# Performance work log

Hardware: AMD Instinct MI355X
Metric: run time of the kernel (lower is better)

## Reference

```python
"""Hybrid streaming-encoder residual block (1 layer) with two parallel token mixers.

h = adaLN(RMSNorm(x); c). One combined input projection of h feeds
  A) chunkwise-recurrent multi-scale retention (RetNet), chunk-causal;
  B) differential attention (two softmax maps per head, learned lambda), block-causal
     chunk mask, partial rotary (first quarter of each head dim, theta 500000);
plus a SiLU gate path per branch and two per-channel sigmoid merge gates.
Each branch is SiLU-gated, projected to D_MODEL, the two branches are merged
by their sigmoid gates, then one output projection, post-RMSNorm and an adaLN
gate before the residual add.

Inputs: x (BATCH, SEQ, D_MODEL) f32, c (BATCH, D_MODEL) f32,
        positions (BATCH, SEQ) int32, plus per-layer weights (leading DEPTH axis).
Output: (BATCH, SEQ, D_MODEL).
"""
import math
import jax, jax.numpy as jnp
from jax import lax
import numpy as np

D_MODEL = 1024
BATCH = 8
SEQ = 4096
DEPTH = 1

CHUNK = 64
RMS_EPS = 1e-6
GN_EPS = 1e-5
RET_HEAD_DIM = 256
RET_HEADS = D_MODEL // RET_HEAD_DIM
RET_WIDTH = RET_HEADS * RET_HEAD_DIM
RET_THETA = 10000.0
DIFF_HEAD_DIM = 64
DIFF_HEADS = D_MODEL // (2 * DIFF_HEAD_DIM)
DIFF_QK_WIDTH = 2 * DIFF_HEADS * DIFF_HEAD_DIM
DIFF_V_WIDTH = DIFF_HEADS * 2 * DIFF_HEAD_DIM
DIFF_ROT_DIM = DIFF_HEAD_DIM // 4
ROPE_THETA = 500000.0
Q_BLOCK = 128
SPLIT_SIZES = (RET_WIDTH, RET_WIDTH, RET_WIDTH, RET_WIDTH,
               DIFF_QK_WIDTH, DIFF_QK_WIDTH, DIFF_V_WIDTH, DIFF_V_WIDTH,
               D_MODEL, D_MODEL)
IN_WIDTH = sum(SPLIT_SIZES)
SPLIT_POINTS = tuple(int(s) for s in np.cumsum(SPLIT_SIZES)[:-1])


def rms_norm(x, g):
    xf = x.astype(jnp.float32)
    y = xf * lax.rsqrt(jnp.mean(xf * xf, axis=-1, keepdims=True) + RMS_EPS)
    return (y * g.astype(jnp.float32)).astype(x.dtype)


def rope(x, pos, rot_dim, theta):
    half = rot_dim // 2
    inv_freq = theta ** (-jnp.arange(half, dtype=jnp.float32) * 2.0 / rot_dim)
    ang = pos.astype(jnp.float32)[:, :, None] * inv_freq
    cos = jnp.cos(ang)[:, :, None, :].astype(x.dtype)
    sin = jnp.sin(ang)[:, :, None, :].astype(x.dtype)
    x1 = x[..., :half]
    x2 = x[..., half:rot_dim]
    return jnp.concatenate([x1 * cos - x2 * sin, x2 * cos + x1 * sin, x[..., rot_dim:]], axis=-1)


def retention(q, k, v, pos, norm_g):
    B, S, H, d = q.shape
    N = S // CHUNK
    f32 = jnp.float32
    q = rope(q.astype(f32), pos, d, RET_THETA)
    k = rope(k.astype(f32), pos, d, RET_THETA) * (d ** -0.5)
    v = v.astype(f32)
    log_gamma = jnp.log1p(-jnp.exp(jnp.linspace(math.log(1.0 / 32), math.log(1.0 / 512), H, dtype=f32)))
    idx = jnp.arange(CHUNK, dtype=f32)
    decay_intra = jnp.exp(jnp.abs(idx[:, None] - idx[None, :])[None] * log_gamma[:, None, None])
    xi = jnp.exp((idx + 1.0)[None] * log_gamma[:, None])
    zeta = jnp.exp((CHUNK - 1.0 - idx)[None] * log_gamma[:, None])
    g_chunk = jnp.exp(CHUNK * log_gamma)

    def to_chunks(t):
        return t.reshape(B, N, CHUNK, H, d).transpose(1, 0, 3, 2, 4)

    qc, kc, vc = to_chunks(q), to_chunks(k), to_chunks(v)
    scores = jnp.einsum('nbhcd,nbhmd->nbhcm', qc, kc) * decay_intra[None, None]
    intra = jnp.einsum('nbhcm,nbhmd->nbhcd', scores, vc)

    def step(state, inp):
        q_n, k_n, v_n = inp
        inter = jnp.einsum('bhcd,bhde->bhce', q_n, state) * xi[None, :, :, None]
        state = state * g_chunk[None, :, None, None] + jnp.einsum(
            'bhcd,bhce->bhde', k_n * zeta[None, :, :, None], v_n)
        return state, inter

    state0 = jnp.zeros((B, H, d, d), f32)
    _, inter = lax.scan(step, state0, (qc, kc, vc))
    o = intra + inter
    mu = jnp.mean(o, axis=-1, keepdims=True)
    var = jnp.mean(jnp.square(o - mu), axis=-1, keepdims=True)
    o = (o - mu) * lax.rsqrt(var + GN_EPS)
    o = o.transpose(1, 0, 3, 2, 4).reshape(B, S, H * d) * norm_g.astype(f32)
    return o


def diff_attention(q, k, v, pos, lq1, lk1, lq2, lk2, subln_g, lambda_init):
    B, S, _ = q.shape
    H, hd = DIFF_HEADS, DIFF_HEAD_DIM
    f32 = jnp.float32
    q = rope(q.reshape(B, S, 2 * H, hd), pos, DIFF_ROT_DIM, ROPE_THETA) * (hd ** -0.5)
    k = rope(k.reshape(B, S, 2 * H, hd), pos, DIFF_ROT_DIM, ROPE_THETA)
    q = q.transpose(0, 2, 1, 3)
    k = k.transpose(0, 2, 1, 3)
    v = v.reshape(B, S, H, 2 * hd).transpose(0, 2, 1, 3)
    lam = (jnp.exp(jnp.sum(lq1.astype(f32) * lk1.astype(f32)))
           - jnp.exp(jnp.sum(lq2.astype(f32) * lk2.astype(f32))) + lambda_init)
    key_chunk = jnp.arange(S) // CHUNK

    def attend_block(blk):
        start = blk * Q_BLOCK
        qb = lax.dynamic_slice_in_dim(q, start, Q_BLOCK, axis=2)
        s = jnp.einsum('bhqd,bhkd->bhqk', qb, k).astype(f32)
        q_chunk = (start + jnp.arange(Q_BLOCK)) // CHUNK
        s = jnp.where(key_chunk[None, :] <= q_chunk[:, None], s, -jnp.inf)
        p = jax.nn.softmax(s, axis=-1).reshape(B, H, 2, Q_BLOCK, S)
        a = p[:, :, 0] - lam * p[:, :, 1]
        return jnp.einsum('bhqk,bhkd->bhqd', a.astype(v.dtype), v)

    o = lax.map(attend_block, jnp.arange(S // Q_BLOCK))
    o = o.transpose(1, 0, 3, 2, 4).reshape(B, S, H, 2 * hd)
    o = rms_norm(o, subln_g) * (1.0 - lambda_init)
    return o.reshape(B, S, H * 2 * hd)


def setup_inputs(seed: int = 0) -> dict:
    key = jax.random.key(seed)
    ks = jax.random.split(key, 20)
    f32 = jnp.float32
    D = D_MODEL

    def nrm(k, shape, scale):
        return jax.random.normal(k, shape, f32) * scale

    x = jax.random.normal(ks[0], (BATCH, SEQ, D), f32)
    c = jax.random.normal(ks[1], (BATCH, D), f32)
    offsets = jax.random.randint(ks[2], (BATCH, 1), 0, 64, dtype=jnp.int32) * CHUNK
    positions = (offsets + jnp.arange(SEQ, dtype=jnp.int32)[None, :]).astype(jnp.int32)
    return {
        'x': x,
        'c': c,
        'positions': positions,
        'ada_w': nrm(ks[3], (DEPTH, D, 3 * D), D ** -0.5),
        'ada_b': nrm(ks[4], (DEPTH, 3 * D), 0.01),
        'pre_norm_g': 1.0 + nrm(ks[5], (DEPTH, D), 0.02),
        'w_in': nrm(ks[6], (DEPTH, D, IN_WIDTH), D ** -0.5),
        'ret_norm_g': 1.0 + nrm(ks[7], (DEPTH, RET_WIDTH), 0.02),
        'diff_lambda_q1': nrm(ks[8], (DEPTH, DIFF_HEAD_DIM), 0.1),
        'diff_lambda_k1': nrm(ks[9], (DEPTH, DIFF_HEAD_DIM), 0.1),
        'diff_lambda_q2': nrm(ks[10], (DEPTH, DIFF_HEAD_DIM), 0.1),
        'diff_lambda_k2': nrm(ks[11], (DEPTH, DIFF_HEAD_DIM), 0.1),
        'diff_subln_g': 1.0 + nrm(ks[12], (DEPTH, 2 * DIFF_HEAD_DIM), 0.02),
        'w_branch_ret': nrm(ks[13], (DEPTH, RET_WIDTH, D), RET_WIDTH ** -0.5),
        'w_branch_diff': nrm(ks[14], (DEPTH, DIFF_V_WIDTH, D), DIFF_V_WIDTH ** -0.5),
        'w_out': nrm(ks[15], (DEPTH, D, D), D ** -0.5),
        'post_norm_g': 1.0 + nrm(ks[16], (DEPTH, D), 0.02),
    }


def reference(x, c, positions, ada_w, ada_b, pre_norm_g, w_in, ret_norm_g,
              diff_lambda_q1, diff_lambda_k1, diff_lambda_q2, diff_lambda_k2,
              diff_subln_g, w_branch_ret, w_branch_diff, w_out, post_norm_g):
    B, S, D = x.shape
    for l in range(DEPTH):
        lambda_init = 0.8 - 0.6 * math.exp(-0.3 * l)
        mod = jax.nn.silu(c) @ ada_w[l] + ada_b[l]
        shift, scale, gate = jnp.split(mod, 3, axis=-1)
        h = rms_norm(x, pre_norm_g[l]) * (1.0 + scale[:, None, :]) + shift[:, None, :]
        proj = h @ w_in[l]
        (rq, rk, rv, rg, dq, dk, dv, dg, m_ret, m_diff) = jnp.split(proj, SPLIT_POINTS, axis=-1)

        y_ret = retention(rq.reshape(B, S, RET_HEADS, RET_HEAD_DIM),
                          rk.reshape(B, S, RET_HEADS, RET_HEAD_DIM),
                          rv.reshape(B, S, RET_HEADS, RET_HEAD_DIM),
                          positions, ret_norm_g[l]).astype(x.dtype)
        y_ret = y_ret * jax.nn.silu(rg)

        y_diff = diff_attention(dq, dk, dv, positions,
                                diff_lambda_q1[l], diff_lambda_k1[l],
                                diff_lambda_q2[l], diff_lambda_k2[l],
                                diff_subln_g[l], lambda_init).astype(x.dtype)
        y_diff = y_diff * jax.nn.silu(dg)

        merged = (jax.nn.sigmoid(m_ret) * (y_ret @ w_branch_ret[l])
                  + jax.nn.sigmoid(m_diff) * (y_diff @ w_branch_diff[l]))
        out = merged @ w_out[l]
        x = x + gate[:, None, :] * rms_norm(out, post_norm_g[l])
    return x
```

## Files before the change

### kernel.hip

```cpp
#include <hip/hip_runtime.h>
#include <hip/hip_cooperative_groups.h>
#include <cstdio>
#include <cstdint>
namespace cg = cooperative_groups;

#define TIDTAB_OFF (147456 - 64)
__device__ __forceinline__ int hw_wave_slot() { return (int)(__builtin_amdgcn_s_getreg((5 << 11) | 4) & 63u); }
__device__ __forceinline__ int lane_now() { int l; asm volatile("v_mbcnt_lo_u32_b32 %0, -1, 0\n\tv_mbcnt_hi_u32_b32 %0, -1, %0" : "=v"(l)); return l; }
__device__ __forceinline__ int tid_now() {
    extern __shared__ __attribute__((aligned(16))) unsigned char lds_raw[];
    const int w = __builtin_amdgcn_readfirstlane((int)((volatile __attribute__((address_space(3))) unsigned char*)lds_raw)[TIDTAB_OFF + hw_wave_slot()]);
    return w * 64 + lane_now();
}
namespace pg8 {
#define PG8_LAS __attribute__((address_space(3)))
typedef unsigned short bf16_t;
typedef short bf16x8 __attribute__((ext_vector_type(8)));
typedef float f32x4 __attribute__((ext_vector_type(4)));
typedef unsigned u32x4 __attribute__((ext_vector_type(4)));
constexpr int BM = 256, BK = 64, HALF = 128, HTB = HALF * BK * 2  , STAGE_BYTES = 8 * HTB, NXCD = 8, WGM = 8;

__host__ __device__ __forceinline__ int lds_byte(int r, int c) { const int st = (r >> 4) * 2 + (c >> 5), rr = r & 15, cc = c & 31, ob = rr * 64 + cc * 2; return st * 1024 + (ob ^ (((ob >> 9) & 1) << 5)); }
__host__ __device__ __forceinline__ void stage_rc(int b, int& R, int& C) { const int st = b / 1024, sb = b % 1024, swz = sb ^ (((sb >> 9) & 1) << 5); R = (st >> 1) * 16 + swz / 64; C = (st & 1) * 32 + (swz % 64) / 2; }
__host__ __device__ __forceinline__ int perm32(int rho) { const int n = rho >> 4, i = rho & 15; return 8 * (i >> 2) + 4 * n + (i & 3); }
// ... 367 lines not shown
}

struct Args {
    const float* x; const float* c; const int* pos; const float* ada_w; const float* ada_b; const float* pre_g; const float* w_in; const float* ret_g;
    const float* lq1; const float* lk1; const float* lq2; const float* lk2; const float* subln_g; const float* w_br; const float* w_bd; const float* w_out; const float* post_g;
    float* out; unsigned char* ws;
};

#define XB_TMO      128
#define XB_XCNT(j)  (256  + 64 * (j))
#define XB_XSUB(j)  (1280 + 64 * (j))
#define XB_XGEN(j)  (2304 + 64 * (j))
#define XB_TOP      3328
#define XB_TOPGEN   3392
#define XCD_BAR_WORDS 3456
#define XB_SPIN_CAP (1u << 18)

__device__ __forceinline__ unsigned xb_ld(unsigned* p)              { return __hip_atomic_load(p, __ATOMIC_RELAXED, __HIP_MEMORY_SCOPE_AGENT); }
__device__ __forceinline__ unsigned xb_add(unsigned* p, unsigned v) { return __hip_atomic_fetch_add(p, v, __ATOMIC_RELAXED, __HIP_MEMORY_SCOPE_AGENT); }
__device__ __forceinline__ unsigned xb_xcc_id() { return (unsigned)__builtin_amdgcn_s_getreg((3 << 11) | 20) & 0xFu; }
#define XB_SPIN(cond, bar) do { unsigned _sp = 0; while (cond) { __builtin_amdgcn_s_sleep(1); \
    if ((++_sp & 255u) == 0u) { if (xb_ld(&(bar)[XB_TMO])) break; if (_sp > XB_SPIN_CAP) { atomicAdd(&(bar)[XB_TMO], 1u); break; } } } } while (0)

struct XcdBarrier {
    unsigned* bar; unsigned x;
    volatile LAS unsigned* st;
};

__device__ __forceinline__ XcdBarrier xcd_barrier_post(unsigned* bar, volatile LAS unsigned* st) {
    XcdBarrier b; b.bar = bar; b.x = xb_xcc_id(); b.st = st;
    if (tid_now() == 0) (void)xb_add(&bar[XB_XCNT(b.x)], 1u);
    return b;
}
__device__ __forceinline__ void xcd_barrier_complete(unsigned* bar, unsigned x, unsigned& nloc, unsigned& nx) {
    const unsigned G = gridDim.x * gridDim.y * gridDim.z;
    unsigned sum, cnt, mine, sp = 0u;
    for (;;) {
        sum = 0u; cnt = 0u; mine = 0u;
#pragma unroll
        for (unsigned j = 0; j < 16; ++j) { const unsigned c = xb_ld(&bar[XB_XCNT(j)]); sum += c; cnt += (c > 0u) ? 1u : 0u; mine = (j == x) ? c : mine; }
        if (sum == G) break;
        __builtin_amdgcn_s_sleep(1);
        if ((++sp & 255u) == 0u) { if (xb_ld(&bar[XB_TMO])) break; if (sp > XB_SPIN_CAP) { atomicAdd(&bar[XB_TMO], 1u); break; } }
    }
    nloc = mine > 0u ? mine : 1u; nx = cnt > 0u ? cnt : 1u;
}

__device__ __forceinline__ void xcd_barrier(const XcdBarrier& b) {
    asm volatile("s_waitcnt vmcnt(0)" ::: "memory");
    __syncthreads();
    if (tid_now() == 0) {
        unsigned* bar = b.bar;
        __builtin_amdgcn_s_waitcnt(0);
        unsigned nloc = b.st[0], nx = b.st[1];
        if (nloc == 0u) { xcd_barrier_complete(bar, b.x, nloc, nx); b.st[0] = nloc; b.st[1] = nx; }
        const unsigned old = xb_add(&bar[XB_XSUB(b.x)], 1u);
        const unsigned gen = old / nloc;
        if (old + 1u == (gen + 1u) * nloc) {
            __builtin_amdgcn_fence(__ATOMIC_RELEASE, "agent");
            asm volatile("s_waitcnt vmcnt(0)" ::: "memory");
            const unsigned og = xb_add(&bar[XB_TOP], 1u);
            const unsigned tg = og / nx;
            if (og + 1u == (tg + 1u) * nx) xb_add(&bar[XB_TOPGEN], 1u);
            else XB_SPIN(xb_ld(&bar[XB_TOPGEN]) == tg, bar);
            __builtin_amdgcn_fence(__ATOMIC_ACQUIRE, "agent");
            xb_add(&bar[XB_XGEN(b.x)], 1u);
            asm volatile("s_waitcnt vmcnt(0)" ::: "memory");
        } else {
            XB_SPIN(xb_ld(&bar[XB_XGEN(b.x)]) == gen, bar);
            __builtin_amdgcn_fence(__ATOMIC_ACQUIRE, "agent");
            asm volatile("s_waitcnt vmcnt(0)" ::: "memory");
        }
    }
    __syncthreads();
}

template <bool PERMQK>
__device__ __forceinline__ void p0_transpose_item(const float* W, int K, int N, bf16* WT, LAS float* scr, int item, int lane) {
    const int nblk = N / 32, kb = item / nblk, nb = item % nblk, k0 = 64 * kb, n0 = 32 * nb;
    int nsrc = n0 + (lane & 31);
    if (PERMQK) { if (nsrc >= 4096 && nsrc < 6144 && (nsrc & 63) < 16) { const int p = nsrc & 15; nsrc = (nsrc & ~15) | (p & 3) | ((p & 4) << 1) | ((p & 8) >> 1); } }
    float wv[32];
#pragma unroll
    for (int i = 0; i < 32; ++i) wv[i] = W[(size_t)(k0 + 2 * i + (lane >> 5)) * N + nsrc];
    const float csc = !PERMQK ? 1.0f : (nsrc >= 1024 && nsrc < 2048) ? 0.0625f : (nsrc >= 8192) ? 1.4426950408889634f : 1.0f;
#pragma unroll
    for (int i = 0; i < 32; ++i) scr[(2 * i + (lane >> 5)) * 33 + (lane & 31)] = wv[i] * csc;
    asm volatile("s_waitcnt lgkmcnt(0)" ::: "memory");
    const int c = lane & 7;
#pragma unroll
    for (int j = 0; j < 4; ++j) { const int n = (lane >> 3) + 8 * j; const LAS float* s = scr + (8 * c) * 33 + n;
        u32x4 o; o.x = pk2(s[0 * 33], s[1 * 33]); o.y = pk2(s[2 * 33], s[3 * 33]); o.z = pk2(s[4 * 33], s[5 * 33]); o.w = pk2(s[6 * 33], s[7 * 33]);
        *(u32x4*)(WT + (size_t)(n0 + n) * K + k0 + 8 * c) = o; }
    asm volatile("s_waitcnt lgkmcnt(0)" ::: "memory");
}
__device__ __forceinline__ void p0_mod_item(const float* c, const float* ada_w, float* modp, int item, int lane) {
    const int jg = item % 48, ks = item / 48, j = jg * 64 + lane;
    float w[64];
#pragma unroll
    for (int kk = 0; kk < 64; ++kk) w[kk] = ada_w[(size_t)(ks * 64 + kk) * 3072 + j];
    const int kq = ks * 64 + lane;
    float sc[8], acc[8];
#pragma unroll
    for (int b = 0; b < 8; ++b) { sc[b] = pg8::silu_f(c[b * 1024 + kq]); acc[b] = 0.f; }
#pragma unroll
    for (int kk = 0; kk < 64; ++kk)
#pragma unroll
        for (int b = 0; b < 8; ++b) acc[b] += __uint_as_float((unsigned)__builtin_amdgcn_readlane((int)__float_as_uint(sc[b]), kk)) * w[kk];
    float* o = modp + (size_t)ks * 8 * 3072 + j;
#pragma unroll
    for (int b = 0; b < 8; ++b) o[b * 3072] = acc[b];
}
__device__ __forceinline__ float mod_value(const float* modp, const float* ada_b, int b, int j) {
    float s = 0.f;
#pragma unroll
    for (int ks = 0; ks < 16; ++ks) s += modp[((size_t)ks * 8 + b) * 3072 + j];
    return s + ada_b[j];
}

constexpr int AT_SLOT = 32768, AT_WS = 4 * AT_SLOT, AT_EP = 0, AT_EPP = 132;
__device__ __forceinline__ void glds16(const void* gsrc, unsigned lds_dst) { unsigned keep;
    asm volatile("s_mov_b32 %0, m0\n\ts_mov_b32 m0, %2\n\ts_nop 0\n\tglobal_load_lds_dwordx4 %1, off\n\ts_mov_b32 m0, %0" : "=&s"(keep) : "v"(gsrc), "s"(lds_dst) : "memory"); }
__device__ __forceinline__ void glds16s(const void* sbase, unsigned voff, unsigned lds_dst) { unsigned keep;
    asm volatile("s_mov_b32 %0, m0\n\ts_mov_b32 m0, %3\n\ts_nop 0\n\tglobal_load_lds_dwordx4 %1, %2\n\ts_mov_b32 m0, %0" : "=&s"(keep) : "v"(voff), "s"(sbase), "s"(lds_dst) : "memory"); }
#define AT_WAIT_BAR(N) asm volatile("s_waitcnt vmcnt(" #N ") lgkmcnt(0)\n\ts_barrier" ::: "memory")
#define AT_Z16 (f32x16){0.f, 0.f, 0.f, 0.f, 0.f, 0.f, 0.f, 0.f, 0.f, 0.f, 0.f, 0.f, 0.f, 0.f, 0.f, 0.f}
#define AT_SB() __builtin_amdgcn_sched_barrier(0)
__device__ __forceinline__ float at_max3(float a, float b, float c) { float r; asm("v_max3_f32 %0, %1, %2, %3" : "=v"(r) : "v"(a), "v"(b), "v"(c)); return r; }
__device__ __forceinline__ float at_max2(float a, float b) { float r; asm("v_max_f32_e32 %0, %1, %2" : "=v"(r) : "v"(a), "v"(b)); return r; }
__device__ __forceinline__ float at_add(float a, float b) { float r; asm("v_add_f32_e32 %0, %1, %2" : "=v"(r) : "v"(a), "v"(b)); return r; }
__device__ __forceinline__ float at_rowmax(const f32x16& p0, const f32x16& p1) {
    float a = at_max3(p0[0], p0[1], p1[0]), b = at_max3(p0[2], p0[3], p1[1]); a = at_max3(a, p1[2], p1[3]);
#pragma unroll
    for (int r = 4; r < 16; r += 4) { a = at_max3(a, p0[r], p0[r + 1]); b = at_max3(b, p0[r + 2], p0[r + 3]); a = at_max3(a, p1[r], p1[r + 1]); b = at_max3(b, p1[r + 2], p1[r + 3]); }
    const float m = at_max2(a, b);
    const auto rr = __builtin_amdgcn_permlane32_swap(__float_as_uint(m), __float_as_uint(m), false, false);
    return at_max2(__uint_as_float(rr[0]), __uint_as_float(rr[1]));
}
__device__ __forceinline__ void at_first(const LAS unsigned char* sbK, int koff, const bf16x8 (&qf)[4], bf16x8 (&pa)[4], float& m_run, f32x16& negm) {
    f32x16 p0, p1;
#pragma unroll
    for (int s = 0; s < 4; ++s) {
        const LAS unsigned char* kp = sbK + (koff ^ (s * 32));
        const bf16x8 a0 = *(const LAS bf16x8*)kp, a1 = *(const LAS bf16x8*)(kp + 8192);
        if (s == 0) { p0 = __builtin_amdgcn_mfma_f32_32x32x16_bf16(a0, qf[0], AT_Z16, 0, 0, 0); p1 = __builtin_amdgcn_mfma_f32_32x32x16_bf16(a1, qf[0], AT_Z16, 0, 0, 0); }
        else { p0 = __builtin_amdgcn_mfma_f32_32x32x16_bf16(a0, qf[s], p0, 0, 0, 0); p1 = __builtin_amdgcn_mfma_f32_32x32x16_bf16(a1, qf[s], p1, 0, 0, 0); }
    }
    const float mx = at_rowmax(p0, p1);
    m_run = mx;
#pragma unroll
    for (int r = 0; r < 16; ++r) negm[r] = -mx;
    unsigned pw[16];
#pragma unroll
    for (int j = 0; j < 8; ++j) { pw[j] = cvtpk(__builtin_amdgcn_exp2f(p0[2 * j] - mx), __builtin_amdgcn_exp2f(p0[2 * j + 1] - mx)); pw[8 + j] = cvtpk(__builtin_amdgcn_exp2f(p1[2 * j] - mx), __builtin_amdgcn_exp2f(p1[2 * j + 1] - mx)); }
#pragma unroll
    for (int k = 0; k < 4; ++k) pa[k] = __builtin_bit_cast(bf16x8, (u32x4){pw[4 * k], pw[4 * k + 1], pw[4 * k + 2], pw[4 * k + 3]});
}
template <bool NEXT, bool MASKABLE = false>
__device__ __forceinline__ void at_step(const LAS unsigned char* sbK, const LAS unsigned char* sbV, int koff, int r32, int hi, int vb, int vx, const bf16x8 (&qf)[4], f32x16 (&o)[4], float& l_run,
                                        bf16x8 (&pc)[4], float& m_run, f32x16& negm, LAS float* wsf, bool mask_next = false) {
    f32x16 pS0, pS1;
    bool resc = false; float alpha = 1.0f;
    typedef __bf16 at_bf2 __attribute__((ext_vector_type(2)));
#define AT_RS(k_) do { const u32x4 w_ = __builtin_bit_cast(u32x4, pc[(k_) >> 1]); const at_bf2 one2_ = __builtin_bit_cast(at_bf2, 0x3F803F80u); \
        rs0 = __builtin_amdgcn_fdot2_f32_bf16(__builtin_bit_cast(at_bf2, ((k_) & 1) ? w_.z : w_.x), one2_, rs0, false); \
        rs1 = __builtin_amdgcn_fdot2_f32_bf16(__builtin_bit_cast(at_bf2, ((k_) & 1) ? w_.w : w_.y), one2_, rs1, false); } while (0)
    float rs0 = 0.f, rs1 = 0.f;
    if (NEXT) {
        bf16x8 kf[8];
#define AT_KLD(s_) do { const LAS unsigned char* kp_ = sbK + (koff ^ ((s_) * 32)); kf[2 * (s_)] = *(const LAS bf16x8*)kp_; kf[2 * (s_) + 1] = *(const LAS bf16x8*)(kp_ + 8192); } while (0)
        AT_KLD(0); AT_KLD(1);
        pS0 = __builtin_amdgcn_mfma_f32_32x32x16_bf16(kf[0], qf[0], negm, 0, 0, 0);
        pS1 = __builtin_amdgcn_mfma_f32_32x32x16_bf16(kf[1], qf[0], negm, 0, 0, 0);
        AT_KLD(2);
        pS0 = __builtin_amdgcn_mfma_f32_32x32x16_bf16(kf[2], qf[1], pS0, 0, 0, 0);
        pS1 = __builtin_amdgcn_mfma_f32_32x32x16_bf16(kf[3], qf[1], pS1, 0, 0, 0);
        AT_KLD(3);
        pS0 = __builtin_amdgcn_mfma_f32_32x32x16_bf16(kf[4], qf[2], pS0, 0, 0, 0);
        pS1 = __builtin_amdgcn_mfma_f32_32x32x16_bf16(kf[5], qf[2], pS1, 0, 0, 0);
        pS0 = __builtin_amdgcn_mfma_f32_32x32x16_bf16(kf[6], qf[3], pS0, 0, 0, 0);
        pS1 = __builtin_amdgcn_mfma_f32_32x32x16_bf16(kf[7], qf[3], pS1, 0, 0, 0);
#undef AT_KLD
        if (MASKABLE) { if (mask_next) {
#pragma unroll
            for (int r = 0; r < 16; ++r) { pS0[r] = -1e30f; pS1[r] = -1e30f; } } }
        const float mx = at_rowmax(pS0, pS1);
        if (__any(mx > 8.0f)) {
            const float dl = fmaxf(mx, 0.f); m_run += dl; alpha = __builtin_amdgcn_exp2f(-dl); resc = true;
#pragma unroll
            for (int r = 0; r < 16; ++r) { pS0[r] -= dl; pS1[r] -= dl; negm[r] = -m_run; }
        }
    }
    if (!NEXT) { }
    {
        const LAS unsigned char* vp0 = sbV + 16384 + vb;
#define AT_VF(d_, ks_) cat8(tr_read(vp0 + (ks_) * 4096 + (((d_) * 64) ^ vx)), tr_read(vp0 + (ks_) * 4096 + 2048 + (((d_) * 64) ^ vx)))
        constexpr int PF = 3, RING = PF + 1;
        bf16x8 vfr[RING];
#pragma unroll
        for (int j = 0; j < PF; ++j) vfr[j] = AT_VF(j & 3, j >> 2);
        unsigned pt[4];
#pragma unroll
        for (int j = 0; j < 16; ++j) { const int ks = j >> 2, d = j & 3;
            if (j + PF < 16) vfr[(j + PF) % RING] = AT_VF((j + PF) & 3, (j + PF) >> 2);
            o[d] = __builtin_amdgcn_mfma_f32_32x32x16_bf16(pc[ks], vfr[j % RING], o[d], 0, 0, 0);
            if (NEXT) { if (j < 8) pt[d] = cvtpk(__builtin_amdgcn_exp2f(pS0[2 * j]), __builtin_amdgcn_exp2f(pS0[2 * j + 1]));
                        else pt[d] = cvtpk(__builtin_amdgcn_exp2f(pS1[2 * j - 16]), __builtin_amdgcn_exp2f(pS1[2 * j - 15])); }
            AT_SB();
            if (d == 3) {
                AT_RS(2 * ks); AT_RS(2 * ks + 1);
                if (NEXT) pc[ks] = __builtin_bit_cast(bf16x8, (u32x4){pt[0], pt[1], pt[2], pt[3]});
                AT_SB(); }
        }
#undef AT_VF
    }
#undef AT_RS
    l_run += rs0 + rs1;
    if (resc) {
        if (hi == 0) wsf[r32] = alpha;
        asm volatile("s_waitcnt lgkmcnt(0)" ::: "memory");
        l_run *= alpha;
#pragma unroll
        for (int r = 0; r < 16; ++r) { const float a = wsf[crow(r, hi)];
#pragma unroll
            for (int d = 0; d < 4; ++d) o[d][r] *= a;
            AT_SB(); }
    }
}
__device__ __forceinline__ void attn_unit(LAS unsigned char* lds, const bf16* DQ, const bf16* DK, const bf16* DV, const bf16* DG, bf16* YD, const float* subln_g, float lam, int b, int h, int jq, unsigned* qctr, volatile LAS unsigned* qslot) {
    int tid_ = tid_now(); asm volatile("" : "+v"(tid_));
    const int tid = tid_, lane = tid & 63, wid = __builtin_amdgcn_readfirstlane(tid >> 6), r32 = lane & 31, hi = lane >> 5, rg = wid & 3, map = wid >> 2;
    const size_t rowbase = (size_t)b * SEQ; const int q0 = jq * 128;
    f32x16 o[4];
#pragma unroll
    for (int i = 0; i < 4; ++i) o[i] = (f32x16){0.f, 0.f, 0.f, 0.f, 0.f, 0.f, 0.f, 0.f, 0.f, 0.f, 0.f, 0.f, 0.f, 0.f, 0.f, 0.f};
    float m_run = 0.f;
    const int NT = 2 * jq + 2, my_nt = 2 * jq + 1 + (rg >> 1);
    LAS float* wsf = (LAS float*)(lds + AT_WS) + wid * 64;
    unsigned kof[2], vof[2];
#pragma unroll
    for (int i = 0; i < 2; ++i) { const int key = 8 * wid + 4 * i + (lane >> 4);
        kof[i] = (unsigned)((key * 128 + ((lane & 15) ^ (key & 15)) * 8) * 2); vof[i] = (unsigned)((key * 128 + ((lane & 15) ^ ((key & 3) << 2)) * 8) * 2); }
    const char* kg = (const char*)(DK + ((size_t)(b * 8 + h) * SEQ) * 128); const char* vg = (const char*)(DV + ((size_t)(b * 8 + h) * SEQ) * 128);
    const unsigned lds0 = (unsigned)(uintptr_t)lds;
#define AT_DMA(t, slot) do { const char* sk_ = kg + (size_t)(t) * 16384; const char* sv_ = vg + (size_t)(t) * 16384; const unsigned d_ = (unsigned)__builtin_amdgcn_readfirstlane((int)(lds0 + (unsigned)((slot) * AT_SLOT + wid * 2048))); \
        glds16s(sk_, kof[0], d_); glds16s(sk_, kof[1], d_ + 1024u); glds16s(sv_, vof[0], d_ + 16384u); glds16s(sv_, vof[1], d_ + 16384u + 1024u); } while (0)
    const int koff = r32 * 256 + ((map * 128 + hi * 16) ^ ((r32 & 15) * 16));
    const int vb = (4 * hi + ((lane & 15) >> 2)) * 256 + ((lane >> 4) & 1) * 32 + (lane & 3) * 8, vx = ((lane & 15) >> 2) * 64;
    bf16x8 pa[4]; f32x16 negm; float l_run = 0.f;
    AT_DMA(0, 0); AT_DMA(1, 1); if (NT > 2) AT_DMA(2, 2);
    bf16x8 qf[4];
    { const bf16* qp = DQ + (rowbase + q0 + rg * 32 + r32) * 1024 + h * 128 + map * 64 + hi * 8;
#pragma unroll
      for (int s = 0; s < 4; ++s) qf[s] = *(const bf16x8*)(qp + s * 16); }
    asm volatile("s_waitcnt vmcnt(0)" : "+v"(qf[0]), "+v"(qf[1]), "+v"(qf[2]), "+v"(qf[3]) :: "memory");
    if (NT > 2) AT_WAIT_BAR(8); else AT_WAIT_BAR(4);
    at_first(lds, koff, qf, pa, m_run, negm);
#define AT_TOP(t_) do { if ((t_) + 2 < NT) AT_WAIT_BAR(4); else AT_WAIT_BAR(0);        \
        if ((t_) + 3 < NT) AT_DMA((t_) + 3, ((t_) + 3) & 3); } while (0)
#define AT_SLOTP(t_) (lds + ((t_) & 3) * AT_SLOT)
    for (int t = 0; t + 1 < NT; ++t) {
        AT_TOP(t);
        at_step<true, true>(AT_SLOTP(t + 1), AT_SLOTP(t), koff, r32, hi, vb, vx, qf, o, l_run, pa, m_run, negm, wsf, (t + 2 == NT) && (my_nt != NT));
    }
    AT_TOP(NT - 1);
    at_step<false>(AT_SLOTP(NT), AT_SLOTP(NT - 1), koff, r32, hi, vb, vx, qf, o, l_run, pa, m_run, negm, wsf);
#undef AT_TOP
#undef AT_SLOTP
    int te_ = tid_now(); asm volatile("" : "+v"(te_));
    const int tid2 = te_, lane2 = tid2 & 63, r32b = lane2 & 31, hib = lane2 >> 5;
    { const auto lr = __builtin_amdgcn_permlane32_swap(__float_as_uint(l_run), __float_as_uint(l_run), false, false);
      const float f = (map ? lam : 1.0f) * __builtin_amdgcn_rcpf(__uint_as_float(lr[0]) + __uint_as_float(lr[1]));
      if (hib == 0) wsf[r32b] = f;
      asm volatile("s_waitcnt lgkmcnt(0)" ::: "memory");
#pragma unroll
      for (int r = 0; r < 16; ++r) { const float a = wsf[crow(r, hib)];
#pragma unroll
          for (int d = 0; d < 4; ++d) o[d][r] *= a; } }
    LAS float* ep = (LAS float*)(lds + AT_EP);
    const int rowE = tid2 >> 2, segE = tid2 & 3;
    const size_t offE = (rowbase + q0 + rowE) * 1024 + h * 128 + segE * 32;
    u32x4 gE[4];
#pragma unroll
    for (int i = 0; i < 4; ++i) gE[i] = *(const u32x4*)(DG + offE + 8 * i);
    f32x4 sgE[8];
#pragma unroll
    for (int i = 0; i < 8; ++i) sgE[i] = *(const f32x4*)(subln_g + segE * 32 + 4 * i);
    unsigned qnext = 1u; { const unsigned z_ = 0u; if (tid2 == 0) asm volatile("global_atomic_add %0, %1, %0, %2 sc0" : "+v"(qnext) : "v"(z_), "s"(qctr) : "memory"); }
#define AT_EBAR() asm volatile("s_waitcnt lgkmcnt(0)\n\ts_barrier" ::: "memory")
    AT_EBAR();
    if (map == 1) {
#pragma unroll
        for (int r = 0; r < 16; ++r)
#pragma unroll
            for (int d = 0; d < 4; ++d) ep[(rg * 32 + crow(r, hib)) * AT_EPP + d * 32 + r32b] = o[d][r];
    }
    AT_EBAR();
    if (map == 0) {
#pragma unroll
        for (int r = 0; r < 16; ++r)
#pragma unroll
            for (int d = 0; d < 4; ++d) { LAS float* e = ep + (rg * 32 + crow(r, hib)) * AT_EPP + d * 32 + r32b; *e = o[d][r] - *e; }
    }
    AT_EBAR();
#undef AT_EBAR
    { const int row = rowE, seg = segE;
      const LAS float* e = ep + row * AT_EPP + seg * 32;
      f32x4 v[8]; float ss = 0.f;
#pragma unroll
      for (int i = 0; i < 8; ++i) { v[i] = *(const LAS f32x4*)(e + 4 * i); ss += (v[i][0] * v[i][0] + v[i][1] * v[i][1]) + (v[i][2] * v[i][2] + v[i][3] * v[i][3]); }
      ss += __shfl_xor(ss, 1); ss += __shfl_xor(ss, 2);
      const float rstd = 0.8f * __builtin_amdgcn_rsqf(ss * (1.0f / 128.0f) + 1e-6f);
      const size_t off = offE;
#pragma unroll
      for (int i = 0; i < 4; ++i) {
          const u32x4 g = gE[i];
          const f32x4 s0 = sgE[2 * i], s1 = sgE[2 * i + 1];
          const f32x4 a = v[2 * i], c = v[2 * i + 1]; u32x4 w;
          w.x = cvtpk(a[0] * rstd * s0[0] * bflo(g.x), a[1] * rstd * s0[1] * bfhi(g.x)); w.y = cvtpk(a[2] * rstd * s0[2] * bflo(g.y), a[3] * rstd * s0[3] * bfhi(g.y));
          w.z = cvtpk(c[0] * rstd * s1[0] * bflo(g.z), c[1] * rstd * s1[1] * bfhi(g.z)); w.w = cvtpk(c[2] * rstd * s1[2] * bflo(g.w), c[3] * rstd * s1[3] * bfhi(g.w));
          *(u32x4*)(YD + off + 8 * i) = w; } }
    asm volatile("s_waitcnt vmcnt(4)" : "+v"(qnext) :: "memory");
    if (tid2 == 0) qslot[0] = qnext;
    asm volatile("s_waitcnt lgkmcnt(0)\n\ts_barrier" ::: "memory");
#undef AT_DMA
}

constexpr int RT_Q = 0, RT_K0 = 32768, RT_V = 98304, RT_S = 131072, RT_SP = 144, RT_ST = 140288, RT_NG = 144384;
__device__ __forceinline__ int rt_swz(int row) { return ((row & 3) << 2) | ((row >> 2) & 3); }
__device__ __forceinline__ void ret_unit(LAS unsigned char* lds, const bf16* RQ, const bf16* RK, const bf16* RV, const bf16* RG, bf16* YR, const float* ret_g, int b, int h) {
    int tid_ = tid_now(); asm volatile("" : "+v"(tid_));
    const int tid = tid_, lane = tid & 63, wid = __builtin_amdgcn_readfirstlane(tid >> 6);
    const float lg2 = __builtin_log2f(1.0f - __builtin_exp2f(-5.0f - (4.0f / 3.0f) * (float)h));
    if (tid < 256) ((LAS float*)(lds + RT_NG))[tid] = ret_g[h * 256 + tid];
    f32x16 st[8];
#pragma unroll
    for (int T = 0; T < 8; ++T) st[T] = (f32x16){0.f, 0.f, 0.f, 0.f, 0.f, 0.f, 0.f, 0.f, 0.f, 0.f, 0.f, 0.f, 0.f, 0.f, 0.f, 0.f};
    const unsigned lds0 = (unsigned)(uintptr_t)lds;
    unsigned qko[4];
#pragma unroll
    for (int i = 0; i < 4; ++i) { const int row = 8 * wid + 2 * i + (lane >> 5), c = (lane & 31) ^ rt_swz(row); qko[i] = (unsigned)((row * 1024 + h * 256 + c * 8) * 2); }
    const unsigned vo = (unsigned)(((lane >> 2) * 1024 + h * 256 + wid * 32 + (lane & 3) * 8) * 2);
    const char* qg = (const char*)(RQ + (size_t)b * SEQ * 1024); const char* kg = (const char*)(RK + (size_t)b * SEQ * 1024); const char* vg = (const char*)(RV + (size_t)b * SEQ * 1024);
#define RT_DMA_QK(gbase, n_, ldsoff) do { const char* sb_ = (gbase) + (size_t)(n_) * (64 * 1024 * 2); const unsigned d_ = (unsigned)__builtin_amdgcn_readfirstlane((int)(lds0 + (unsigned)((ldsoff) + wid * 4096))); \
        glds16s(sb_, qko[0], d_); glds16s(sb_, qko[1], d_ + 1024u); glds16s(sb_, qko[2], d_ + 2048u); glds16s(sb_, qko[3], d_ + 3072u); } while (0)
#define RT_DMA_V(n_) do { const char* sb_ = vg + (size_t)(n_) * (64 * 1024 * 2); const unsigned d_ = (unsigned)__builtin_amdgcn_readfirstlane((int)(lds0 + (unsigned)(RT_V + wid * 4096))); \
        glds16s(sb_, vo, d_); glds16s(sb_ + 16 * 1024 * 2, vo, d_ + 1024u); glds16s(sb_ + 32 * 1024 * 2, vo, d_ + 2048u); glds16s(sb_ + 48 * 1024 * 2, vo, d_ + 3072u); } while (0)
    RT_DMA_QK(qg, 0, RT_Q); RT_DMA_QK(kg, 0, RT_K0); RT_DMA_QK(kg, 1, RT_K0 + 32768); RT_DMA_V(0);
    asm volatile("s_waitcnt vmcnt(0) lgkmcnt(0)\n\ts_barrier" ::: "memory");
// ... 111 lines not shown
#pragma unroll
            for (int g = 0; g < 4; ++g) {
                const u32x2 gv = gt[ct][g];
                const f32x4 ng = *(const LAS f32x4*)(lds + RT_NG + (wid * 32 + 8 * g + 4 * hi) * 4);
                const float y0 = (ao[ct][4 * g] - mean) * rstd * ng[0] * bflo(gv.x), y1 = (ao[ct][4 * g + 1] - mean) * rstd * ng[1] * bfhi(gv.x);
                const float y2 = (ao[ct][4 * g + 2] - mean) * rstd * ng[2] * bflo(gv.y), y3 = (ao[ct][4 * g + 3] - mean) * rstd * ng[3] * bfhi(gv.y);
                *(u32x2*)(YR + tokoff + 8 * g) = (u32x2){cvtpk(y0, y1), cvtpk(y2, y3)}; } }
    }
    asm volatile("s_waitcnt vmcnt(0) lgkmcnt(0)" ::: "memory");
    __syncthreads();
#undef RT_DMA_QK
#undef RT_DMA_V
}

__global__ void __launch_bounds__(NTHREADS, 2) fwd_megakernel(Args a) {
    extern __shared__ __attribute__((aligned(16))) unsigned char lds_raw[];
    LAS unsigned char* lds = (LAS unsigned char*)lds_raw;
    { const int t0 = threadIdx.x; if ((t0 & 63) == 0) ((volatile LAS unsigned char*)lds)[TIDTAB_OFF + hw_wave_slot()] = (unsigned char)(t0 >> 6); }
    __syncthreads();
    int tidk_ = tid_now(); asm volatile("" : "+v"(tidk_));
    const int tid = tidk_, lane = tid & 63, wave = __builtin_amdgcn_readfirstlane(tid >> 6);
    const int G = gridDim.x, blk = blockIdx.x;
    unsigned char* ws = a.ws;
    unsigned* ctl = (unsigned*)(ws + WS_CTL);
    float* modp = (float*)(ws + WS_MODP);
    bf16 *Win_t = (bf16*)(ws + WS_WIN), *Wr_t = (bf16*)(ws + WS_WR), *Wd_t = (bf16*)(ws + WS_WD), *Wo_t = (bf16*)(ws + WS_WO);
    float* ssq = (float*)(ws + WS_SSQ);
    bf16 *Hb = (bf16*)(ws + WS_H), *RQ = (bf16*)(ws + WS_RQ), *RK = (bf16*)(ws + WS_RK), *RV = (bf16*)(ws + WS_RV), *RG = (bf16*)(ws + WS_RG), *DQ = (bf16*)(ws + WS_DQ), *DK = (bf16*)(ws + WS_DK);
    bf16 *DV = (bf16*)a.out, *DG = (bf16*)a.out + (size_t)M * 1024;
    volatile LAS unsigned* MISC = (volatile LAS unsigned*)(lds + LDS_BYTES - 192);
    if (tid < 32) MISC[tid] = 0u;
    __syncthreads();
    const unsigned bar_x = (unsigned)__builtin_amdgcn_readfirstlane((int)xcd_barrier_post(ctl + CW_BAR, MISC).x);
#define GRID_BAR() do { XcdBarrier b_; { unsigned* p_ = (unsigned*)(a.ws + WS_CTL) + CW_BAR; asm volatile("" : "+s"(p_)); b_.bar = p_; } b_.x = bar_x; b_.st = (volatile LAS unsigned*)(lds + LDS_BYTES - 192); xcd_barrier(b_); } while (0)

    for (int rep_ = 0; rep_ < REP_P0; ++rep_)
    {
        LAS float* scr = (LAS float*)(lds + wave * 16384);
        constexpr int I_IN = (D / 64) * (NPROJ / 32), I_SQ = (D / 64) * (D / 32), I_MOD = 48 * 16;
        constexpr int NITEMS = I_IN + 3 * I_SQ;
        for (int it = wave * G + blk; it < I_MOD; it += NWAVES * G) p0_mod_item(a.c, a.ada_w, modp, it, lane);
        const int t_lo = (int)((long)NITEMS * blk / G), t_hi = (int)((long)NITEMS * (blk + 1) / G);
        for (;;) {
            unsigned idx = 0; if (lane == 0) idx = __hip_atomic_fetch_add((LAS unsigned*)(lds + LDS_BYTES - 192 + 80), 1u, __ATOMIC_RELAXED, __HIP_MEMORY_SCOPE_WORKGROUP);
            const int it = t_lo + __builtin_amdgcn_readfirstlane((int)idx);
            if (it >= t_hi) break;
            int r = it;
            if (r < I_IN) { p0_transpose_item<true>(a.w_in, D, NPROJ, Win_t, scr, r, lane); continue; } r -= I_IN;
            if (r < I_SQ) { p0_transpose_item<false>(a.w_br, D, D, Wr_t, scr, r, lane); continue; } r -= I_SQ;
            if (r < I_SQ) { p0_transpose_item<false>(a.w_bd, D, D, Wd_t, scr, r, lane); continue; } r -= I_SQ;
            p0_transpose_item<false>(a.w_out, D, D, Wo_t, scr, r, lane);
        }
    }
    GRID_BAR();

    for (int rep_ = 0; rep_ < REP_P1; ++rep_)
    {
        int tid = tid_now(); asm volatile("" : "+v"(tid)); const int lane = tid & 63, wave = __builtin_amdgcn_readfirstlane(tid >> 6);
        int blko = blockIdx.x; asm volatile("" : "+s"(blko));
        const int rows_per = M / G, row_lo = blko * rows_per, b = row_lo / SEQ;
        LAS float* gs = (LAS float*)(lds + 131072); LAS float* sh = gs + 1024;
        __syncthreads();
        for (int k = tid; k < 1024; k += NTHREADS) {
            gs[k] = a.pre_g[k] * (1.0f + mod_value(modp, a.ada_b, b, 1024 + k));
            sh[k] = mod_value(modp, a.ada_b, b, k);
        }
        __syncthreads();
        f32x4 vnx[2][4];
        { const f32x4* xr0 = (const f32x4*)(a.x + (size_t)(row_lo + wave) * D) + lane; const f32x4* xr1 = xr0 + (size_t)NWAVES * (D / 4);
#pragma unroll
          for (int j = 0; j < 4; ++j) { vnx[0][j] = __builtin_nontemporal_load(xr0 + 64 * j); vnx[1][j] = __builtin_nontemporal_load(xr1 + 64 * j); } }
        for (int r = wave; r < rows_per; r += 2 * NWAVES) {
            const int m0 = row_lo + r, m1 = m0 + NWAVES;
            f32x4 v[2][4]; float s0 = 0.f, s1 = 0.f;
#pragma unroll
            for (int j = 0; j < 4; ++j) { v[0][j] = vnx[0][j]; v[1][j] = vnx[1][j]; }
            if (r + 2 * NWAVES < rows_per) { const f32x4* xr0 = (const f32x4*)(a.x + (size_t)(m0 + 2 * NWAVES) * D) + lane; const f32x4* xr1 = xr0 + (size_t)NWAVES * (D / 4);
#pragma unroll
                for (int j = 0; j < 4; ++j) { vnx[0][j] = __builtin_nontemporal_load(xr0 + 64 * j); vnx[1][j] = __builtin_nontemporal_load(xr1 + 64 * j); } }
#pragma unroll
            for (int j = 0; j < 4; ++j) { s0 += (v[0][j][0] * v[0][j][0] + v[0][j][1] * v[0][j][1]) + (v[0][j][2] * v[0][j][2] + v[0][j][3] * v[0][j][3]);
                                          s1 += (v[1][j][0] * v[1][j][0] + v[1][j][1] * v[1][j][1]) + (v[1][j][2] * v[1][j][2] + v[1][j][3] * v[1][j][3]); }
            const float rstd0 = __builtin_amdgcn_rsqf(wave_sum(s0) * (1.0f / D) + 1e-6f), rstd1 = __builtin_amdgcn_rsqf(wave_sum(s1) * (1.0f / D) + 1e-6f);
            u32x2 h0[4], h1[4];
#pragma unroll
            for (int j = 0; j < 4; ++j) { const int k = 4 * lane + 256 * j;
                const f32x4 g4 = *(const LAS f32x4*)(gs + k), s4 = *(const LAS f32x4*)(sh + k);
                h0[j] = (u32x2){pk2(v[0][j][0] * rstd0 * g4[0] + s4[0], v[0][j][1] * rstd0 * g4[1] + s4[1]), pk2(v[0][j][2] * rstd0 * g4[2] + s4[2], v[0][j][3] * rstd0 * g4[3] + s4[3])};
                h1[j] = (u32x2){pk2(v[1][j][0] * rstd1 * g4[0] + s4[0], v[1][j][1] * rstd1 * g4[1] + s4[1]), pk2(v[1][j][2] * rstd1 * g4[2] + s4[2], v[1][j][3] * rstd1 * g4[3] + s4[3])}; }
            const bool odd = lane & 1;
#pragma unroll
            for (int jp = 0; jp < 2; ++jp) {
#pragma unroll
                for (int rr = 0; rr < 2; ++rr) { const u32x2 A = rr ? h1[2 * jp] : h0[2 * jp], B = rr ? h1[2 * jp + 1] : h0[2 * jp + 1];
                    const u32x2 snd = odd ? A : B;
                    const u32x2 rcv = (u32x2){(unsigned)__shfl_xor((int)snd.x, 1), (unsigned)__shfl_xor((int)snd.y, 1)};
                    const u32x4 w = odd ? (u32x4){rcv.x, rcv.y, B.x, B.y} : (u32x4){A.x, A.y, rcv.x, rcv.y};
                    bf16* rowp = Hb + (size_t)(rr ? m1 : m0) * D + 256 * (2 * jp + (odd ? 1 : 0)) + 8 * (lane >> 1);
                    *(u32x4*)rowp = w; }
            }
        }
    }
    GRID_BAR();

    for (int rep_ = 0; rep_ < REP_P2; ++rep_)
    {
        pg8::Gemm g{Hb, Win_t, M, NMIX, D}; pg8::StaticOrder S; S.init(M, NMIX, G, blk);
        pg8::EpiInProj E{RQ, RK, RV, RG, DQ, DK, DV, DG, a.pos};
        pg8::gemm_phase<pg8::EpiInProj, pg8::StaticOrder, true, true>(lds, g, S, E);
    }
    GRID_BAR();

    {
#ifndef SKIP_RET
        if (blk < BATCH * 4) ret_unit(lds, RQ, RK, RV, RG, RQ, a.ret_g, blk >> 2, blk & 3);
#endif
        int tid = tid_now(); asm volatile("" : "+v"(tid)); const int lane = tid & 63;
        float d1 = a.lq1[lane] * a.lk1[lane], d2 = a.lq2[lane] * a.lk2[lane];
        d1 = wave_sum(d1); d2 = wave_sum(d2);
        const float lam = __uint_as_float((unsigned)__builtin_amdgcn_readfirstlane((int)__float_as_uint(__expf(d1) - __expf(d2) + 0.2f)));
        volatile LAS unsigned* qslot = MISC + 16;
        __syncthreads();
        if (tid == 0) qslot[0] = atomicAdd(ctl, 1u);
        __syncthreads();
        for (;;) {
            const unsigned idx = qslot[0];
            if (idx >= 2048u) break;
            const int jq = 31 - (int)(idx >> 6), bh = (int)(idx & 63);
            attn_unit(lds, DQ, DK, DV, DG, DQ, a.subln_g, lam, bh >> 3, bh & 7, jq, ctl, qslot);
        }
    }
    GRID_BAR();

    for (int rep_ = 0; rep_ < REP_P4; ++rep_)
    {
        pg8::Gemm g{Hb, Win_t + (size_t)NMIX * D, M, NGATE, D}; pg8::StaticOrder S; S.init(M, NGATE, G, blk);
        pg8::EpiSigmoid E{RK, RV};
        pg8::gemm_phase<pg8::EpiSigmoid, pg8::StaticOrder, true, true>(lds, g, S, E);
    }
    static_assert(NGATE == 2 * D, "gate tiles (pm, pn) and (pm, pn + 4) must land on the workgroup that runs branch tile (pm, pn)");

    for (int rep_ = 0; rep_ < REP_P5; ++rep_)
    {
        pg8::StaticOrder S; S.init(M, D, G, blk);
        { pg8::Gemm g{RQ, Wr_t, M, D, D}; pg8::EpiGate<false> E{RK, nullptr, DK}; pg8::gemm_phase<pg8::EpiGate<false>, pg8::StaticOrder, true, true>(lds, g, S, E); }
        { pg8::Gemm g{DQ, Wd_t, M, D, D}; pg8::EpiGate<true> E{RV, DK, DK}; pg8::gemm_phase<pg8::EpiGate<true>, pg8::StaticOrder, true, true>(lds, g, S, E); }
    }
    GRID_BAR();

    for (int rep_ = 0; rep_ < REP_P6; ++rep_)
    {
        pg8::Gemm g{DK, Wo_t, M, D, D}; pg8::StaticOrder S; S.init(M, D, G, blk);
        pg8::EpiOutSsq E{Hb, ssq};
        pg8::gemm_phase<pg8::EpiOutSsq, pg8::StaticOrder, true, true>(lds, g, S, E);
    }
    GRID_BAR();

    for (int rep_ = 0; rep_ < REP_P7; ++rep_)
    {
        int tid = tid_now(); asm volatile("" : "+v"(tid)); const int lane = tid & 63, wave = __builtin_amdgcn_readfirstlane(tid >> 6);
        int blko = blockIdx.x; asm volatile("" : "+s"(blko));
        const int rows_per = M / G, row_lo = blko * rows_per, b = row_lo / SEQ;
        LAS float* gp = (LAS float*)lds;
        __syncthreads();
        for (int k = tid; k < 1024; k += NTHREADS) gp[k] = a.post_g[k] * mod_value(modp, a.ada_b, b, 2048 + k);
        __syncthreads();
        f32x4 xn[2][4]; u32x2 on[2][4]; float sn0, sn1;
#define P7_FETCH(m0_) do { const int m0f = (m0_), m1f = m0f + NWAVES; \
            const f32x4* xr0 = (const f32x4*)(a.x + (size_t)m0f * D) + lane; const f32x4* xr1 = (const f32x4*)(a.x + (size_t)m1f * D) + lane; \
            const u32x2* ob0 = (const u32x2*)(Hb + (size_t)m0f * D) + lane; const u32x2* ob1 = (const u32x2*)(Hb + (size_t)m1f * D) + lane; \
            _Pragma("unroll") for (int j = 0; j < 4; ++j) { xn[0][j] = __builtin_nontemporal_load(xr0 + 64 * j); on[0][j] = __builtin_nontemporal_load(ob0 + 64 * j); \
                                                            xn[1][j] = __builtin_nontemporal_load(xr1 + 64 * j); on[1][j] = __builtin_nontemporal_load(ob1 + 64 * j); } \
            sn0 = (lane < 16) ? ssq[(size_t)m0f * 16 + lane] : 0.f; sn1 = (lane < 16) ? ssq[(size_t)m1f * 16 + lane] : 0.f; } while (0)
        P7_FETCH(row_lo + wave);
        for (int r = wave; r < rows_per; r += 2 * NWAVES) {
            const int m0 = row_lo + r, m1 = m0 + NWAVES;
            f32x4 xv[2][4]; u32x2 ov[2][4];
#pragma unroll
            for (int j = 0; j < 4; ++j) { xv[0][j] = xn[0][j]; xv[1][j] = xn[1][j]; ov[0][j] = on[0][j]; ov[1][j] = on[1][j]; }
            const float s0 = sn0, s1 = sn1;
            if (r + 2 * NWAVES < rows_per) P7_FETCH(m0 + 2 * NWAVES);
            const float rstd0 = __builtin_amdgcn_rsqf(wave_sum(s0) * (1.0f / D) + 1e-6f), rstd1 = __builtin_amdgcn_rsqf(wave_sum(s1) * (1.0f / D) + 1e-6f);
            f32x4* yo0 = (f32x4*)(a.out + (size_t)m0 * D) + lane; f32x4* yo1 = (f32x4*)(a.out + (size_t)m1 * D) + lane;
#pragma unroll
            for (int j = 0; j < 4; ++j) { const int k = 4 * lane + 256 * j; const f32x4 g4 = *(const LAS f32x4*)(gp + k);
                f32x4 y0, y1;
                y0[0] = xv[0][j][0] + bflo(ov[0][j].x) * rstd0 * g4[0]; y0[1] = xv[0][j][1] + bfhi(ov[0][j].x) * rstd0 * g4[1]; y0[2] = xv[0][j][2] + bflo(ov[0][j].y) * rstd0 * g4[2]; y0[3] = xv[0][j][3] + bfhi(ov[0][j].y) * rstd0 * g4[3];
                y1[0] = xv[1][j][0] + bflo(ov[1][j].x) * rstd1 * g4[0]; y1[1] = xv[1][j][1] + bfhi(ov[1][j].x) * rstd1 * g4[1]; y1[2] = xv[1][j][2] + bflo(ov[1][j].y) * rstd1 * g4[2]; y1[3] = xv[1][j][3] + bfhi(ov[1][j].y) * rstd1 * g4[3];
                __builtin_nontemporal_store(y0, yo0 + 64 * j); __builtin_nontemporal_store(y1, yo1 + 64 * j); }
        }
    }
}

extern "C" void kernel_launch(void* const* d_in, const int* in_sizes, int n_in, void* d_out, int out_size, void* d_ws, size_t ws_size, hipStream_t stream) {
    static int grid = 0;
    if (grid == 0) {
        if (n_in != 17 || in_sizes[0] != M * D || out_size != M * D || ws_size < WS_END) { fprintf(stderr, "kernel_launch: unexpected shapes (n_in %d, ws %zu)\n", n_in, ws_size); grid = -1; return; }
        int dev = 0, cus = 0, per_cu = 0;
        if (hipGetDevice(&dev) != hipSuccess || hipDeviceGetAttribute(&cus, hipDeviceAttributeMultiprocessorCount, dev) != hipSuccess) { grid = -1; return; }
        if (hipFuncSetAttribute((const void*)fwd_megakernel, hipFuncAttributeMaxDynamicSharedMemorySize, LDS_BYTES) != hipSuccess) { fprintf(stderr, "kernel_launch: hipFuncSetAttribute failed\n"); grid = -1; return; }
        if (hipOccupancyMaxActiveBlocksPerMultiprocessor(&per_cu, (const void*)fwd_megakernel, NTHREADS, LDS_BYTES) != hipSuccess || per_cu < 1) { fprintf(stderr, "kernel_launch: occupancy query failed (%d)\n", per_cu); (void)hipGetLastError(); grid = -1; return; }
        grid = cus * (per_cu < 1 ? 1 : 1);
        if (grid != 256) { fprintf(stderr, "kernel_launch: built for 256 CUs, device has %d\n", cus); grid = -1; return; }
        for (int c = 0; c < grid; ++c) { pg8::StaticOrder Sg, Sb; Sg.init(M, NGATE, grid, c); Sb.init(M, D, grid, c); pg8::Unit ub, ug; bool ok = true;
            for (int i = 0; Sb.next(i, ub) && ok; ++i) { bool f0 = false, f1 = false;
                for (int k = 0; Sg.next(k, ug); ++k) { if (ug.pm == ub.pm && ug.pn == ub.pn) f0 = true; if (ug.pm == ub.pm && ug.pn == ub.pn + 4) f1 = true; }
                ok = f0 && f1; }
            if (!ok) { fprintf(stderr, "kernel_launch: gate / branch tile ownership mismatch (workgroup %d)\n", c); grid = -1; return; } }
    }
    if (grid < 0) return;
    (void)hipMemsetAsync((char*)d_ws + WS_CTL, 0, CTL_BYTES, stream);
    Args a{};
// ... 9 lines not shown
```

Baseline: 1.502 ms.

## Shard attention work queue per XCD, add MFMA priority, simplify RMSNorm store

Splits the single global atomic work counter for differential-attention units into eight per-XCD counters, with work stealing across queues once a local queue is drained, so atomic contention drops and K/V reuse may stay within one XCD's L2. It also raises wave priority during the QK MFMA portion of the attention step and lowers it before the V phase. Weight-transpose and adaLN-mod loads become nontemporal, and the pre-norm output store drops the lane-shuffle packing in favour of direct 8-byte stores. The risks are extra hops and syncs when queues empty, and narrower stores in the norm phase.

```diff
diff --git a/kernel.hip b/kernel.hip
--- a/kernel.hip
+++ b/kernel.hip
@@ -473,7 +473,7 @@
     if (PERMQK) { if (nsrc >= 4096 && nsrc < 6144 && (nsrc & 63) < 16) { const int p = nsrc & 15; nsrc = (nsrc & ~15) | (p & 3) | ((p & 4) << 1) | ((p & 8) >> 1); } }
     float wv[32];
 #pragma unroll
-    for (int i = 0; i < 32; ++i) wv[i] = W[(size_t)(k0 + 2 * i + (lane >> 5)) * N + nsrc];
+    for (int i = 0; i < 32; ++i) wv[i] = __builtin_nontemporal_load(W + (size_t)(k0 + 2 * i + (lane >> 5)) * N + nsrc);
     const float csc = !PERMQK ? 1.0f : (nsrc >= 1024 && nsrc < 2048) ? 0.0625f : (nsrc >= 8192) ? 1.4426950408889634f : 1.0f;
 #pragma unroll
     for (int i = 0; i < 32; ++i) scr[(2 * i + (lane >> 5)) * 33 + (lane & 31)] = wv[i] * csc;
@@ -489,7 +489,7 @@
     const int jg = item % 48, ks = item / 48, j = jg * 64 + lane;
     float w[64];
 #pragma unroll
-    for (int kk = 0; kk < 64; ++kk) w[kk] = ada_w[(size_t)(ks * 64 + kk) * 3072 + j];
+    for (int kk = 0; kk < 64; ++kk) w[kk] = __builtin_nontemporal_load(ada_w + (size_t)(ks * 64 + kk) * 3072 + j);
     const int kq = ks * 64 + lane;
     float sc[8], acc[8];
 #pragma unroll
@@ -549,9 +549,10 @@
 }
 template <bool NEXT, bool MASKABLE = false>
 __device__ __forceinline__ void at_step(const LAS unsigned char* sbK, const LAS unsigned char* sbV, int koff, int r32, int hi, int vb, int vx, const bf16x8 (&qf)[4], f32x16 (&o)[4], float& l_run,
-                                        bf16x8 (&pc)[4], float& m_run, f32x16& negm, LAS float* wsf, bool mask_next = false) {
+                                        bf16x8 (&pc)[4], float& m_run, f32x16& negm, LAS float* wsf, int late, bool mask_next = false) {
     f32x16 pS0, pS1;
     bool resc = false; float alpha = 1.0f;
+    if (NEXT && late) __builtin_amdgcn_s_setprio(1);
     typedef __bf16 at_bf2 __attribute__((ext_vector_type(2)));
 #define AT_RS(k_) do { const u32x4 w_ = __builtin_bit_cast(u32x4, pc[(k_) >> 1]); const at_bf2 one2_ = __builtin_bit_cast(at_bf2, 0x3F803F80u); \
         rs0 = __builtin_amdgcn_fdot2_f32_bf16(__builtin_bit_cast(at_bf2, ((k_) & 1) ? w_.z : w_.x), one2_, rs0, false); \
@@ -586,6 +587,7 @@
     {
         const LAS unsigned char* vp0 = sbV + 16384 + vb;
 #define AT_VF(d_, ks_) cat8(tr_read(vp0 + (ks_) * 4096 + (((d_) * 64) ^ vx)), tr_read(vp0 + (ks_) * 4096 + 2048 + (((d_) * 64) ^ vx)))
+        __builtin_amdgcn_s_setprio(0);
         constexpr int PF = 3, RING = PF + 1;
         bf16x8 vfr[RING];
 #pragma unroll
@@ -652,10 +654,10 @@
 #define AT_SLOTP(t_) (lds + ((t_) & 3) * AT_SLOT)
     for (int t = 0; t + 1 < NT; ++t) {
         AT_TOP(t);
-        at_step<true, true>(AT_SLOTP(t + 1), AT_SLOTP(t), koff, r32, hi, vb, vx, qf, o, l_run, pa, m_run, negm, wsf, (t + 2 == NT) && (my_nt != NT));
+        at_step<true, true>(AT_SLOTP(t + 1), AT_SLOTP(t), koff, r32, hi, vb, vx, qf, o, l_run, pa, m_run, negm, wsf, map, (t + 2 == NT) && (my_nt != NT));
     }
     AT_TOP(NT - 1);
-    at_step<false>(AT_SLOTP(NT), AT_SLOTP(NT - 1), koff, r32, hi, vb, vx, qf, o, l_run, pa, m_run, negm, wsf);
+    at_step<false>(AT_SLOTP(NT), AT_SLOTP(NT - 1), koff, r32, hi, vb, vx, qf, o, l_run, pa, m_run, negm, wsf, map);
 #undef AT_TOP
 #undef AT_SLOTP
     int te_ = tid_now(); asm volatile("" : "+v"(te_));
@@ -933,23 +935,12 @@
             for (int j = 0; j < 4; ++j) { s0 += (v[0][j][0] * v[0][j][0] + v[0][j][1] * v[0][j][1]) + (v[0][j][2] * v[0][j][2] + v[0][j][3] * v[0][j][3]);
                                           s1 += (v[1][j][0] * v[1][j][0] + v[1][j][1] * v[1][j][1]) + (v[1][j][2] * v[1][j][2] + v[1][j][3] * v[1][j][3]); }
             const float rstd0 = __builtin_amdgcn_rsqf(wave_sum(s0) * (1.0f / D) + 1e-6f), rstd1 = __builtin_amdgcn_rsqf(wave_sum(s1) * (1.0f / D) + 1e-6f);
-            u32x2 h0[4], h1[4];
+            u32x2* o80 = (u32x2*)(Hb + (size_t)m0 * D) + lane; u32x2* o81 = (u32x2*)(Hb + (size_t)m1 * D) + lane;
 #pragma unroll
             for (int j = 0; j < 4; ++j) { const int k = 4 * lane + 256 * j;
                 const f32x4 g4 = *(const LAS f32x4*)(gs + k), s4 = *(const LAS f32x4*)(sh + k);
-                h0[j] = (u32x2){pk2(v[0][j][0] * rstd0 * g4[0] + s4[0], v[0][j][1] * rstd0 * g4[1] + s4[1]), pk2(v[0][j][2] * rstd0 * g4[2] + s4[2], v[0][j][3] * rstd0 * g4[3] + s4[3])};
-                h1[j] = (u32x2){pk2(v[1][j][0] * rstd1 * g4[0] + s4[0], v[1][j][1] * rstd1 * g4[1] + s4[1]), pk2(v[1][j][2] * rstd1 * g4[2] + s4[2], v[1][j][3] * rstd1 * g4[3] + s4[3])}; }
-            const bool odd = lane & 1;
-#pragma unroll
-            for (int jp = 0; jp < 2; ++jp) {
-#pragma unroll
-                for (int rr = 0; rr < 2; ++rr) { const u32x2 A = rr ? h1[2 * jp] : h0[2 * jp], B = rr ? h1[2 * jp + 1] : h0[2 * jp + 1];
-                    const u32x2 snd = odd ? A : B;
-                    const u32x2 rcv = (u32x2){(unsigned)__shfl_xor((int)snd.x, 1), (unsigned)__shfl_xor((int)snd.y, 1)};
-                    const u32x4 w = odd ? (u32x4){rcv.x, rcv.y, B.x, B.y} : (u32x4){A.x, A.y, rcv.x, rcv.y};
-                    bf16* rowp = Hb + (size_t)(rr ? m1 : m0) * D + 256 * (2 * jp + (odd ? 1 : 0)) + 8 * (lane >> 1);
-                    *(u32x4*)rowp = w; }
-            }
+                o80[64 * j] = (u32x2){pk2(v[0][j][0] * rstd0 * g4[0] + s4[0], v[0][j][1] * rstd0 * g4[1] + s4[1]), pk2(v[0][j][2] * rstd0 * g4[2] + s4[2], v[0][j][3] * rstd0 * g4[3] + s4[3])};
+                o81[64 * j] = (u32x2){pk2(v[1][j][0] * rstd1 * g4[0] + s4[0], v[1][j][1] * rstd1 * g4[1] + s4[1]), pk2(v[1][j][2] * rstd1 * g4[2] + s4[2], v[1][j][3] * rstd1 * g4[3] + s4[3])}; }
         }
     }
     GRID_BAR();
@@ -972,13 +963,22 @@
         const float lam = __uint_as_float((unsigned)__builtin_amdgcn_readfirstlane((int)__float_as_uint(__expf(d1) - __expf(d2) + 0.2f)));
         volatile LAS unsigned* qslot = MISC + 16;
         __syncthreads();
-        if (tid == 0) qslot[0] = atomicAdd(ctl, 1u);
+        unsigned qx = bar_x & 7u;
+        int hops = 0;
+        if (tid == 0) qslot[0] = atomicAdd(ctl + qx, 1u);
         __syncthreads();
         for (;;) {
-            const unsigned idx = qslot[0];
-            if (idx >= 2048u) break;
-            const int jq = 31 - (int)(idx >> 6), bh = (int)(idx & 63);
-            attn_unit(lds, DQ, DK, DV, DG, DQ, a.subln_g, lam, bh >> 3, bh & 7, jq, ctl, qslot);
+            unsigned idx = qslot[0];
+            while (idx >= 256u && hops < 7) {
+                ++hops; qx = (qx + 1u) & 7u;
+                __syncthreads();
+                if (tid == 0) qslot[0] = atomicAdd(ctl + qx, 1u);
+                __syncthreads();
+                idx = qslot[0];
+            }
+            if (idx >= 256u) break;
+            const int jq = 31 - (int)(idx >> 3), bh = (int)qx + 8 * (int)(idx & 7);
+            attn_unit(lds, DQ, DK, DV, DG, DQ, a.subln_g, lam, bh >> 3, bh & 7, jq, ctl + qx, qslot);
         }
     }
     GRID_BAR();
```

Result: no change. 1.485 ms (-1.1%).
